# Kernel tuning notes

Measured on AMD Instinct MI355X. Metric: run time of the kernel, lower is better.

The kernel has to match this reference:

```python
import jax, jax.numpy as jnp
from jax import lax
import numpy as np

D_MODEL = 1024
BATCH = 8
SEQ = 2048
DEPTH = 2
DEC_BATCH = 128
DEC_SEQ = 4
PAST_LEN = 16384

MLSTM_WIDTH = D_MODEL // 2
MLSTM_HEADS = 4
MLSTM_DH = MLSTM_WIDTH // MLSTM_HEADS
MLSTM_CHUNK = 64
SGU_WIDTH = D_MODEL // 4
SGU_HEADS = 4
SGU_DH = SGU_WIDTH // SGU_HEADS
SGU_CHUNK = 128
POOL_WIDTH = D_MODEL - MLSTM_WIDTH - SGU_WIDTH
POOL_WINDOWS = (2, 4, 8, 16)
POOL_GROUPS = len(POOL_WINDOWS)
POOL_DG = POOL_WIDTH // POOL_GROUPS
POOL_BUF = max(POOL_WINDOWS) - 1
PEER_HEADS = 8
PEER_NKEYS = 128
PEER_EXPERTS = PEER_NKEYS ** 2
PEER_TOPK = 16
PEER_DQ = 256
PEER_DK = PEER_DQ // 2
PEER_BLOCK = 128
ALPHA = (2 * DEPTH) ** 0.25
BETA = (8 * DEPTH) ** -0.25
LN_EPS = 1e-5
IN_COLS = 4 * MLSTM_WIDTH + 2 * MLSTM_HEADS + 2 * SGU_WIDTH + POOL_WIDTH
IN_SPLITS = [int(s) for s in np.cumsum([MLSTM_WIDTH] * 4 + [2 * MLSTM_HEADS] + [SGU_WIDTH] * 2 + [POOL_WIDTH])[:-1]]


def layer_norm(x, g, b, eps=LN_EPS):
    xf = x.astype(jnp.float32)
    mu = xf.mean(-1, keepdims=True)
    var = jnp.mean(jnp.square(xf - mu), -1, keepdims=True)
    return ((xf - mu) * lax.rsqrt(var + eps) * g + b).astype(x.dtype)


def mlstm_chunk(state, q, k, v, ig, lf):
    C, n, m = state
    L = q.shape[1]
    b = jnp.cumsum(lf, axis=1)
    causal = jnp.tril(jnp.ones((L, L), bool))
    dlog = b[:, :, None, :] - b[:, None, :, :] + ig[:, None, :, :]
    dlog = jnp.where(causal[None, :, :, None], dlog, -jnp.inf)
    inter = b + m[:, None, :]
    m_t = jnp.maximum(inter, dlog.max(axis=2))
    w_intra = jnp.exp(dlog - m_t[:, :, None, :])
    w_inter = jnp.exp(inter - m_t)
    a = w_intra * jnp.einsum('bthd,bshd->btsh', q, k)
    num = jnp.einsum('btsh,bshd->bthd', a, v) + w_inter[..., None] * jnp.einsum('bhvk,bthk->bthv', C, q)
    den = a.sum(2) + w_inter * jnp.einsum('bhk,bthk->bth', n, q)
    h = num / jnp.maximum(jnp.abs(den), jnp.exp(-m_t))[..., None]
    b_end = b[:, -1]
    dend = b_end[:, None, :] - b + ig
    m_new = jnp.maximum(b_end + m, dend.max(1))
    wc = jnp.exp(dend - m_new[:, None, :])
    dec = jnp.exp(b_end + m - m_new)
    C_new = dec[..., None, None] * C + jnp.einsum('bsh,bshv,bshk->bhvk', wc, v, k)
    n_new = dec[..., None] * n + jnp.einsum('bsh,bshk->bhk', wc, k)
    return (C_new, n_new, m_new), h


def mlstm_scan(state, q, k, v, ig, lf):
    B, T, H, Dh = q.shape
    lc = MLSTM_CHUNK if T % MLSTM_CHUNK == 0 else T
    nc = T // lc

    def to_chunks(a):
        return jnp.moveaxis(a.reshape((B, nc, lc) + a.shape[2:]), 1, 0)

    def step(carry, xs):
        return mlstm_chunk(carry, *xs)

    state, h = lax.scan(step, state, tuple(to_chunks(a) for a in (q, k, v, ig, lf)))
    return state, jnp.moveaxis(h, 0, 1).reshape(B, T, H, Dh)


def pool_mix(p_in, buf, pos0, w_pool, pool_scale):
    B, T, C = p_in.shape
    P = buf.shape[1]
    wmax = max(POOL_WINDOWS)
    xcat = jnp.concatenate([buf.astype(p_in.dtype), p_in], axis=1)
    xpad = jnp.concatenate([jnp.zeros((B, wmax, C), jnp.float32), xcat.astype(jnp.float32)], axis=1)
    cs = jnp.cumsum(xpad, axis=1)
    pos = pos0 + jnp.arange(T)
    start = wmax + P
    outs = []
    for gi, w in enumerate(POOL_WINDOWS):
        sl = slice(gi * POOL_DG, (gi + 1) * POOL_DG)
        wsum = cs[:, start:start + T, sl] - cs[:, start - w:start - w + T, sl]
        cnt = jnp.minimum(pos + 1, w).astype(jnp.float32)[None, :, None]
        outs.append(wsum / cnt - xpad[:, start:start + T, sl])
    pooled = jnp.stack(outs, axis=2)
    y = jnp.einsum('btgd,gde->btge', pooled, w_pool.astype(jnp.float32)).reshape(B, T, C) * pool_scale
    return y.astype(p_in.dtype), xcat[:, -POOL_BUF:]


def token_mixers(xm, mstate, pool_buf, pos0, w_in, b_gate, mh_g, sgu_g, sgu_b, w_s, b_s, w_pool, pool_scale, w_o):
    B, T, _ = xm.shape
    f32 = jnp.float32
    proj = jnp.einsum('btd,de->bte', xm, w_in)
    q, k, v, o, gates, u_s, v_s, p_in = jnp.split(proj, IN_SPLITS, axis=-1)
    hd = lambda a: a.reshape(B, T, MLSTM_HEADS, MLSTM_DH).astype(f32)
    gates = gates.astype(f32) + b_gate
    ig = gates[..., :MLSTM_HEADS]
    lf = jax.nn.log_sigmoid(gates[..., MLSTM_HEADS:])
    mstate, h = mlstm_scan(mstate, hd(q) * MLSTM_DH ** -0.5, hd(k), hd(v), ig, lf)
    h = layer_norm(h, mh_g.reshape(MLSTM_HEADS, MLSTM_DH), 0.0).reshape(B, T, MLSTM_WIDTH)
    y_a = (jax.nn.sigmoid(o.astype(f32)) * h).astype(xm.dtype)
    lc = min(T, SGU_CHUNK)
    vn = layer_norm(v_s.reshape(B, T, SGU_HEADS, SGU_DH), sgu_g.reshape(SGU_HEADS, SGU_DH), sgu_b.reshape(SGU_HEADS, SGU_DH))
    ws = jnp.where(jnp.tril(jnp.ones((lc, lc), bool)), w_s[:, :lc, :lc], 0.0)
    vc = vn.reshape(B, T // lc, lc, SGU_HEADS, SGU_DH)
    mix = jnp.einsum('gts,bcsgd->bctgd', ws, vc) + jnp.swapaxes(b_s[:, :lc], 0, 1)[:, :, None]
    y_b = u_s * mix.reshape(B, T, SGU_WIDTH).astype(xm.dtype)
    y_c, pool_buf = pool_mix(p_in, pool_buf, pos0, w_pool, pool_scale)
    y = jnp.einsum('bte,ed->btd', jnp.concatenate([y_a, y_b, y_c], axis=-1), w_o)
    return y, mstate, pool_buf, vn.reshape(B, T, SGU_WIDTH)


def peer(xm, w_pq, peer_keys, peer_u, peer_v):
    B, T, D = xm.shape
    n = B * T
    x2 = xm.reshape(n, D)
    q = jnp.einsum('nd,de->ne', x2, w_pq).reshape(n, PEER_HEADS, 2, PEER_DK)
    s = jnp.einsum('nhpd,hpkd->nhpk', q, peer_keys).astype(jnp.float32)
    s1, i1 = lax.top_k(s[:, :, 0], PEER_TOPK)
    s2, i2 = lax.top_k(s[:, :, 1], PEER_TOPK)
    cand = (s1[..., :, None] + s2[..., None, :]).reshape(n, PEER_HEADS, PEER_TOPK ** 2)
    cidx = (i1[..., :, None] * PEER_NKEYS + i2[..., None, :]).reshape(n, PEER_HEADS, PEER_TOPK ** 2)
    top_s, top_pos = lax.top_k(cand, PEER_TOPK)
    idx = jnp.take_along_axis(cidx, top_pos, axis=-1)
    g = jax.nn.softmax(top_s, axis=-1)
    pad = (-n) % PEER_BLOCK
    nb = (n + pad) // PEER_BLOCK
    xb = jnp.pad(x2, ((0, pad), (0, 0))).reshape(nb, PEER_BLOCK, D)
    ib = jnp.pad(idx, ((0, pad), (0, 0), (0, 0))).reshape(nb, PEER_BLOCK, PEER_HEADS, PEER_TOPK)
    gb = jnp.pad(g, ((0, pad), (0, 0), (0, 0))).reshape(nb, PEER_BLOCK, PEER_HEADS, PEER_TOPK)

    def expert_block(args):
        xk, ik, gk = args
        act = jax.nn.gelu(jnp.einsum('nd,nhkd->nhk', xk, peer_u[ik]).astype(jnp.float32), approximate=False)
        coef = (gk * act).astype(xk.dtype)
        return jnp.einsum('nhk,nhkd->nd', coef, peer_v[ik])

    out = lax.map(expert_block, (xb, ib, gb)).reshape(nb * PEER_BLOCK, D)[:n]
    return out.reshape(B, T, D)


def trunk_layer(x, c, mstate, pool_buf, pos0, w_ada, b_ada, w_in, b_gate, mh_g, sgu_g, sgu_b, w_s, b_s,
                w_pool, pool_scale, w_o, ln1_g, ln1_b, w_pq, peer_keys, peer_u, peer_v, ln2_g, ln2_b):
    ada = jnp.einsum('bd,de->be', jax.nn.silu(c), w_ada) + b_ada
    sh1, sc1, g1, sh2, sc2, g2 = jnp.split(ada[:, None, :], 6, axis=-1)
    y, mstate, pool_buf, v_rows = token_mixers(x * (1 + sc1) + sh1, mstate, pool_buf, pos0, w_in, b_gate, mh_g,
                                               sgu_g, sgu_b, w_s, b_s, w_pool, pool_scale, w_o)
    x = layer_norm(ALPHA * x + g1 * y, ln1_g, ln1_b)
    y = peer(x * (1 + sc2) + sh2, w_pq, peer_keys, peer_u, peer_v)
    x = layer_norm(ALPHA * x + g2 * y, ln2_g, ln2_b)
    return x, mstate, pool_buf, v_rows


def setup_inputs(seed: int = 0) -> dict:
    key = jax.random.key(seed)
    ks = iter(jax.random.split(key, 32))
    f32 = jnp.float32
    nrm = lambda shape, s: jax.random.normal(next(ks), shape, f32) * s
    D = D_MODEL
    H = MLSTM_HEADS
    fbias = jnp.broadcast_to(jnp.linspace(3.0, 6.0, H), (DEPTH, H))
    b_gate = jnp.concatenate([jnp.zeros((DEPTH, H), f32), fbias], axis=-1)
    return {
        'x_prompt': nrm((BATCH, SEQ, D), 1.0),
        'x_sample': nrm((DEC_BATCH, DEC_SEQ, D), 1.0),
        'state_mlstm_C': nrm((DEPTH, DEC_BATCH, H, MLSTM_DH, MLSTM_DH), 0.1),
        'state_mlstm_n': nrm((DEPTH, DEC_BATCH, H, MLSTM_DH), 0.5),
        'state_mlstm_m': nrm((DEPTH, DEC_BATCH, H), 0.5),
        'state_pool': nrm((DEPTH, DEC_BATCH, POOL_BUF, POOL_WIDTH), 1.0),
        'c_prompt': nrm((BATCH, D), 1.0),
        'c_sample': nrm((DEC_BATCH, D), 1.0),
        'w_ada': nrm((DEPTH, D, 6 * D), 0.5 * D ** -0.5),
        'b_ada': nrm((DEPTH, 6 * D), 0.01),
        'w_in': nrm((DEPTH, D, IN_COLS), D ** -0.5),
        'b_gate': b_gate + nrm((DEPTH, 2 * H), 0.1),
        'mh_g': 1.0 + nrm((DEPTH, MLSTM_WIDTH), 0.01),
        'sgu_g': 1.0 + nrm((DEPTH, SGU_WIDTH), 0.01),
        'sgu_b': nrm((DEPTH, SGU_WIDTH), 0.01),
        'w_s': nrm((DEPTH, SGU_HEADS, SGU_CHUNK, SGU_CHUNK), SGU_CHUNK ** -0.5),
        'b_s': 1.0 + nrm((DEPTH, SGU_HEADS, SGU_CHUNK), 0.01),
        'w_pool': nrm((DEPTH, POOL_GROUPS, POOL_DG, POOL_DG), POOL_DG ** -0.5),
        'pool_scale': 1.0 + nrm((DEPTH, POOL_WIDTH), 0.01),
        'w_o': nrm((DEPTH, D, D), BETA * D ** -0.5),
        'ln1_g': 1.0 + nrm((DEPTH, D), 0.01),
        'ln1_b': nrm((DEPTH, D), 0.01),
        'w_pq': nrm((DEPTH, D, PEER_HEADS * PEER_DQ), D ** -0.5),
        'peer_keys': nrm((DEPTH, PEER_HEADS, 2, PEER_NKEYS, PEER_DK), PEER_DK ** -0.5),
        'peer_u': nrm((DEPTH, PEER_EXPERTS, D), D ** -0.5),
        'peer_v': nrm((DEPTH, PEER_EXPERTS, D), BETA * PEER_HEADS ** -0.5),
        'ln2_g': 1.0 + nrm((DEPTH, D), 0.01),
        'ln2_b': nrm((DEPTH, D), 0.01),
    }


def reference(x_prompt, x_sample, state_mlstm_C, state_mlstm_n, state_mlstm_m, state_pool, c_prompt, c_sample,
              w_ada, b_ada, w_in, b_gate, mh_g, sgu_g, sgu_b, w_s, b_s, w_pool, pool_scale, w_o, ln1_g, ln1_b,
              w_pq, peer_keys, peer_u, peer_v, ln2_g, ln2_b):
    f32 = jnp.float32
    Bp = x_prompt.shape[0]
    xp, xs = x_prompt, x_sample
    pC, pn, pm, pp, sC, sn, sm, sp, sv = ([] for _ in range(9))
    for l in range(DEPTH):
        lp = (w_ada[l], b_ada[l], w_in[l], b_gate[l], mh_g[l], sgu_g[l], sgu_b[l], w_s[l], b_s[l], w_pool[l],
              pool_scale[l], w_o[l], ln1_g[l], ln1_b[l], w_pq[l], peer_keys[l], peer_u[l], peer_v[l], ln2_g[l], ln2_b[l])
# ... rest of the reference not shown
```

## Files before the change

### kernel.hip

```cpp
#include <hip/hip_runtime.h>
#include <hip/hip_cooperative_groups.h>
#include <cstdio>
#include <cstdint>
namespace cg = cooperative_groups;

typedef unsigned short bf16_t;
typedef __attribute__((ext_vector_type(8))) short bf16x8;
typedef __attribute__((ext_vector_type(16))) float f32x16;
typedef __attribute__((ext_vector_type(2))) __bf16 bf2_t;
typedef __attribute__((ext_vector_type(2))) float f32x2;
#define DI __device__ __forceinline__
#define MFMA32(a, b, c) __builtin_amdgcn_mfma_f32_32x32x16_bf16((a), (b), (c), 0, 0, 0)

constexpr int NP = 16384, NS = 512, NT = 16896;
constexpr int NIN = 2944;
constexpr int FS = 776;
constexpr float ALPHA = 1.4142135623730951f;
constexpr float LN_EPS = 1e-5f;
constexpr int CHS = 129 * 128;

struct Params {
  const float *x_prompt, *x_sample, *stC, *stN, *stM, *stPool, *c_prompt, *c_sample;
  const float *w_ada, *b_ada, *w_in, *b_gate, *mh_g, *sgu_g, *sgu_b, *w_s, *b_s, *w_pool, *pool_scale, *w_o,
      *ln1_g, *ln1_b, *w_pq, *peer_keys, *peer_u, *peer_v, *ln2_g, *ln2_b;
// ... 128 lines not shown
      int it = it0;
      if ((G & 7) == 0 && G >= 512) {
        const int x = it0 & 7, slot = it0 >> 3;
        if (slot >= 54) continue;
        it = ((slot / 9) * 8 + x) * 9 + slot % 9;
      }
      const int l = it / 216, rem = it % 216, cb = rem / 9, rg = rem % 9;
      float acc[64];
#pragma unroll
      for (int i = 0; i < 64; ++i) acc[i] = 0.f;
      for (int half = 0; half < 2; ++half) {
#pragma unroll
        for (int q = 0; q < 16; ++q) {
          const int row = rg * 16 + q, rowc = row < 136 ? row : 135;
          const float* cp = (rowc < 8 ? p.c_prompt + rowc * 1024 : p.c_sample + (rowc - 8) * 1024) + half * 512;
          const float m = row < 136 ? 1.f : 0.f;
#pragma unroll
          for (int j = 0; j < 2; ++j) { const float c = cp[tid + 256 * j]; S[(tid + 256 * j) * 16 + q] = m * c / (1.f + __expf(-c)); }
        }
        __syncthreads();
        const float* wp = p.w_ada + ((size_t)l * 1024 + half * 512 + w * 128) * 6144 + cb * 256 + lane * 4;
        const float* sp = S + w * 128 * 16;
#pragma unroll 8
        for (int kk = 0; kk < 128; ++kk) {
          const float4 wv = *(const float4*)(wp + (size_t)kk * 6144);
#pragma unroll
          for (int q4 = 0; q4 < 4; ++q4) {
            const float4 s4 = *(const float4*)(sp + kk * 16 + q4 * 4);
            acc[(q4 * 4 + 0) * 4 + 0] += s4.x * wv.x; acc[(q4 * 4 + 0) * 4 + 1] += s4.x * wv.y; acc[(q4 * 4 + 0) * 4 + 2] += s4.x * wv.z; acc[(q4 * 4 + 0) * 4 + 3] += s4.x * wv.w;
            acc[(q4 * 4 + 1) * 4 + 0] += s4.y * wv.x; acc[(q4 * 4 + 1) * 4 + 1] += s4.y * wv.y; acc[(q4 * 4 + 1) * 4 + 2] += s4.y * wv.z; acc[(q4 * 4 + 1) * 4 + 3] += s4.y * wv.w;
            acc[(q4 * 4 + 2) * 4 + 0] += s4.z * wv.x; acc[(q4 * 4 + 2) * 4 + 1] += s4.z * wv.y; acc[(q4 * 4 + 2) * 4 + 2] += s4.z * wv.z; acc[(q4 * 4 + 2) * 4 + 3] += s4.z * wv.w;
            acc[(q4 * 4 + 3) * 4 + 0] += s4.w * wv.x; acc[(q4 * 4 + 3) * 4 + 1] += s4.w * wv.y; acc[(q4 * 4 + 3) * 4 + 2] += s4.w * wv.z; acc[(q4 * 4 + 3) * 4 + 3] += s4.w * wv.w;
          }
        }
        __syncthreads();
      }
      const float4 bb = *(const float4*)(p.b_ada + l * 6144 + cb * 256 + lane * 4);
#pragma unroll
      for (int pass = 0; pass < 2; ++pass) {
#pragma unroll
        for (int j = 0; j < 32; ++j) S[(w * 32 + j) * 64 + lane] = acc[pass * 32 + j];
        __syncthreads();
#pragma unroll
        for (int rr = 0; rr < 2; ++rr) {
          const int r = 2 * w + rr, row = rg * 16 + pass * 8 + r;
          float o[4];
#pragma unroll
          for (int c = 0; c < 4; ++c) o[c] = S[(0 * 32 + r * 4 + c) * 64 + lane] + S[(1 * 32 + r * 4 + c) * 64 + lane] + S[(2 * 32 + r * 4 + c) * 64 + lane] + S[(3 * 32 + r * 4 + c) * 64 + lane];
          if (row < 136) *(float4*)(p.ada + ((size_t)l * 136 + row) * 6144 + cb * 256 + lane * 4) = make_float4(o[0] + bb.x, o[1] + bb.y, o[2] + bb.z, o[3] + bb.w);
        }
        __syncthreads();
      }
    }
  };
  auto do_transposes = [&]() __attribute__((always_inline)) {
    float* T = (float*)smem;
    for (int it = bidx(); it < 3008; it += G) {
      const int l = it / 1504; int j = it % 1504;
      const float* src; bf16_t* dst; int ldsrc, kind;
      if (j < 736) { kind = 0; src = p.w_in + (size_t)l * 1024 * 2824; ldsrc = 2824; dst = p.WinT + (size_t)l * NIN * 1024; }
      else if (j < 992) { j -= 736; kind = 1; src = p.w_o + (size_t)l * 1024 * 1024; ldsrc = 1024; dst = p.WoT + (size_t)l * 1024 * 1024; }
      else { j -= 992; kind = 2; src = p.w_pq + (size_t)l * 1024 * 2048; ldsrc = 2048; dst = p.WpqT + (size_t)l * 2048 * 1024; }
      const int nt = j >> 4, kt = j & 15;
      const int tn = tid & 63, tk0 = tid >> 6;
      const int n = nt * 64 + tn;
      int e = n;
      if (kind == 0) e = n < 2048 ? n : (n < 2816 ? n + 8 : (n < 2824 ? 2048 + (n - 2816) : -1));
#pragma unroll
      for (int i = 0; i < 16; ++i) { const int k = tk0 + 4 * i; T[k * 65 + tn] = e >= 0 ? src[(size_t)(kt * 64 + k) * ldsrc + e] : 0.f; }
      __syncthreads();
      const int nn = tid >> 2, kq = (tid & 3) * 16;
      unsigned pk[8];
#pragma unroll
      for (int q = 0; q < 8; ++q) pk[q] = pack2(T[(kq + 2 * q) * 65 + nn], T[(kq + 2 * q + 1) * 65 + nn]);
      uint4* d4 = (uint4*)(dst + (size_t)(nt * 64 + nn) * 1024 + kt * 64 + kq);
      d4[0] = make_uint4(pk[0], pk[1], pk[2], pk[3]);
      d4[1] = make_uint4(pk[4], pk[5], pk[6], pk[7]);
      __syncthreads();
    }
  };
  auto do_quant = [&]() __attribute__((always_inline)) {
    const size_t nk8 = 524288 / 8;
    for (size_t i = (size_t)bidx() * 256 + tid; i < nk8; i += (size_t)G * 256) {
      const float* s = p.peer_keys + i * 8;
      const float4 a = ((const float4*)s)[0], b = ((const float4*)s)[1];
      *(uint4*)(p.keysb + i * 8) = make_uint4(pack2(a.x, a.y), pack2(a.z, a.w), pack2(b.x, b.y), pack2(b.z, b.w));
    }
    const int lane = tid & 63, w = tid >> 6;
    for (int row0 = (bidx() * 4 + w) * 2; row0 < 65536; row0 += G * 8) {
      float v[2][16];
#pragma unroll
      for (int r = 0; r < 2; ++r) {
        const int row = row0 + r; const int tab = row >> 15, le = row & 32767;
        const float* src = (tab ? p.peer_v : p.peer_u) + (size_t)le * 1024 + lane * 16;
        ld8f(src, v[r]); ld8f(src + 8, v[r] + 8);
      }
#pragma unroll
      for (int r = 0; r < 2; ++r) {
        const int row = row0 + r; const int tab = row >> 15, le = row & 32767, l = le >> 14, e = le & 16383;
        float m = 0.f;
#pragma unroll
        for (int j = 0; j < 16; ++j) m = fmaxf(m, fabsf(v[r][j]));
        m = wmax(m);
        unsigned wd[4];
        if (tab == 0) {
          const float inv = m > 0.f ? 127.f / m : 0.f;
#pragma unroll
          for (int q = 0; q < 4; ++q) {
            const int q0 = (int)rintf(v[r][4 * q] * inv), q1 = (int)rintf(v[r][4 * q + 1] * inv), q2 = (int)rintf(v[r][4 * q + 2] * inv), q3 = (int)rintf(v[r][4 * q + 3] * inv);
            wd[q] = (unsigned)(q0 & 255) | ((unsigned)(q1 & 255) << 8) | ((unsigned)(q2 & 255) << 16) | ((unsigned)(q3 & 255) << 24);
          }
          if (lane == 0) p.uscale[le] = m * (1.f / 127.f);
        } else {
          const float inv = m > 0.f ? 400.f / m : 0.f;
#pragma unroll
          for (int q = 0; q < 4; ++q) {
            int pk = __builtin_amdgcn_cvt_pk_fp8_f32(v[r][4 * q] * inv, v[r][4 * q + 1] * inv, 0, false);
            pk = __builtin_amdgcn_cvt_pk_fp8_f32(v[r][4 * q + 2] * inv, v[r][4 * q + 3] * inv, pk, true);
            wd[q] = (unsigned)pk;
          }
          if (lane == 0) p.vscale[le] = m * (1.f / 400.f);
        }
        unsigned char* dst = (tab ? p.Vq : p.Uq) + (((size_t)(l * 8 + (lane >> 3)) * 16384 + e) << 7) + (lane & 7) * 16;
        *(uint4*)dst = make_uint4(wd[0], wd[1], wd[2], wd[3]);
      }
    }
  };
  if ((bidx() / (gridDim.x >> 1)) & 1) { do_quant(); do_transposes(); do_ada(); }
  else { do_ada(); do_transposes(); do_quant(); }
}

DI void mod_store(bf16_t* dst, const float* x, const float* sc, const float* sh) {
  float s[8], t[8], o[8];
  ld8f(sc, s); ld8f(sh, t);
#pragma unroll
  for (int j = 0; j < 8; ++j) o[j] = x[j] * (1.f + s[j]) + t[j];
  *(uint4*)dst = pack8(o);
}

DI void phase1(const Params& p) {
  const int tid = tidx(), lane = tid & 63, w = tid >> 6;
  for (int tok = bidx() * 4 + w; tok < NT; tok += gridDim.x * 4) {
    const float* xr = tok < NP ? p.x_prompt + (size_t)tok * 1024 : p.x_sample + (size_t)(tok - NP) * 1024;
    const float* ad = p.ada + (size_t)cond_row(tok) * 6144;
#pragma unroll
    for (int hf = 0; hf < 2; ++hf) {
      const int c = hf * 512 + lane * 8;
      float x[8]; ld8f(xr + c, x);
      mod_store(p.hbf + (size_t)tok * 1024 + c, x, ad + 1024 + c, ad + c);
    }
  }
}

DI void tile_decode(int u, int NTL, int& mt, int& nt) {
  const int per_mg = 8 * NTL;
  const int mg = u / per_mg; int v = u - mg * per_mg;
  const int rm = min(8, 132 - 8 * mg);
  int ng = 0;
  for (;;) { const int cn = min(8, NTL - 8 * ng); const int sz = rm * cn; if (v < sz) { mt = 8 * mg + v / cn; nt = 8 * ng + v % cn; return; } v -= sz; ++ng; }
}
template <class Epi>
DI void gemm_phase(const bf16_t* A, const bf16_t* Bt, int NTL, char* smem, const Epi& epi) {
  const int T = 132 * NTL, G = gridDim.x, bx = bidx();
  if ((G & 7) == 0) {
    const int x = bx & 7, slot = bx >> 3, per = G >> 3;
    const int lo = (int)(((long long)T * x) >> 3), hi = (int)(((long long)T * (x + 1)) >> 3);
    for (int u = lo + slot; u < hi; u += per) { int mt, nt; tile_decode(u, NTL, mt, nt); gemm128(A, Bt, mt * 128, nt * 128, smem, epi); }
  } else {
    for (int t = bx; t < T; t += G) { const int mt = t / NTL, nt = t % NTL; gemm128(A, Bt, mt * 128, nt * 128, smem, epi); }
  }
}

struct EpiA {
  const Params& p; const float* bg;
  DI void operator()(int row4, int col, float v0, float v1, float v2, float v3) const {
    if (col < 2048) {
      const float s = col < 512 ? 0.08838834764831845f : 1.f;
      bf16_t* q = p.qkvo + (size_t)row4 * 2048 + col;
      if (!(col >= 1024 && col < 1536 && row4 < NP)) {
        q[0] = (bf16_t)f2bf(v0 * s); q[2048] = (bf16_t)f2bf(v1 * s); q[4096] = (bf16_t)f2bf(v2 * s); q[6144] = (bf16_t)f2bf(v3 * s);
      }
      if (col >= 512 && col < 1536 && row4 < NP) {
        int cc = col - 512; bf16_t* T = cc < 512 ? p.KT : p.VT; cc &= 511;
        const int hh = cc >> 7, d = cc & 127, b = row4 >> 11, t = row4 & 2047;
        *(uint2*)(T + ((size_t)((b * 4 + hh) * 128 + d)) * 2048 + t) = make_uint2(pack2(v0, v1), pack2(v2, v3));
      }
    } else if (col < 2816) {
      float* f = p.F + (size_t)row4 * FS + (col - 2048);
      f[0] = v0; f[FS] = v1; f[2 * FS] = v2; f[3 * FS] = v3;
    } else if (col < 2824) {
      const int g = col - 2816; const float bb = bg[g];
      float* f = p.F + (size_t)row4 * FS + 768 + g;
      f[0] = v0 + bb; f[FS] = v1 + bb; f[2 * FS] = v2 + bb; f[3 * FS] = v3 + bb;
    }
  }
};
DI void phaseA(const Params& p, int l, char* smem) {
  const bf16_t* Bt = p.WinT + (size_t)l * NIN * 1024;
  EpiA epi{p, p.b_gate + l * 8};
  gemm_phase(p.hbf, Bt, 23, smem, epi);
}

struct EpiC {
  const Params& p; const float* adaL; int l;
  DI void operator()(int row4, int col, float v0, float v1, float v2, float v3) const {
    const float* xr = (l == 0) ? (row4 < NP ? p.x_prompt + (size_t)row4 * 1024 : p.x_sample + (size_t)(row4 - NP) * 1024)
                               : p.XZ + (size_t)row4 * 1024;
    const float g1 = adaL[(size_t)cond_row(row4) * 6144 + 2048 + col];
    const float x0 = xr[col], x1 = xr[1024 + col], x2 = xr[2048 + col], x3 = xr[3072 + col];
    float* z = p.XZ + (size_t)row4 * 1024 + col;
    z[0] = ALPHA * x0 + g1 * v0; z[1024] = ALPHA * x1 + g1 * v1; z[2048] = ALPHA * x2 + g1 * v2; z[3072] = ALPHA * x3 + g1 * v3;
  }
};
DI void phaseC(const Params& p, int l, char* smem) {
  const bf16_t* Bt = p.WoT + (size_t)l * 1024 * 1024;
  EpiC epi{p, p.ada + (size_t)l * 136 * 6144, l};
  gemm_phase(p.hbf, Bt, 8, smem, epi);
}

struct EpiE {
  const Params& p;
  DI void operator()(int row4, int col, float v0, float v1, float v2, float v3) const {
    bf16_t* q = p.qkvo + (size_t)row4 * 2048 + col;
    q[0] = (bf16_t)f2bf(v0); q[2048] = (bf16_t)f2bf(v1); q[4096] = (bf16_t)f2bf(v2); q[6144] = (bf16_t)f2bf(v3);
  }
};
DI void phaseE(const Params& p, int l, char* smem) {
  const bf16_t* Bt = p.WpqT + (size_t)l * 2048 * 1024;
  EpiE epi{p};
  gemm_phase(p.hbf, Bt, 16, smem, epi);
}

DI void phaseD(const Params& p, int l) {
  const int tid = tidx(), lane = tid & 63, w = tid >> 6;
  const float* adaL = p.ada + (size_t)l * 136 * 6144;
  const float* g = p.ln1_g + l * 1024; const float* bta = p.ln1_b + l * 1024;
  for (int tok = bidx() * 4 + w; tok < NT; tok += gridDim.x * 4) {
    float* zr = p.XZ + (size_t)tok * 1024;
    const int c0 = lane * 8, c1 = 512 + lane * 8;
    float z[16]; ld8f(zr + c0, z); ld8f(zr + c1, z + 8);
    float s = 0.f;
#pragma unroll
    for (int j = 0; j < 16; ++j) s += z[j];
    const float mu = wsum(s) * (1.f / 1024.f);
    float q = 0.f;
#pragma unroll
    for (int j = 0; j < 16; ++j) { const float d = z[j] - mu; q += d * d; }
    const float rstd = rsqrtf(wsum(q) * (1.f / 1024.f) + LN_EPS);
    float gg[16], bb[16];
    ld8f(g + c0, gg); ld8f(g + c1, gg + 8); ld8f(bta + c0, bb); ld8f(bta + c1, bb + 8);
#pragma unroll
    for (int j = 0; j < 16; ++j) z[j] = (z[j] - mu) * rstd * gg[j] + bb[j];
    st8f(zr + c0, z); st8f(zr + c1, z + 8);
    const float* ad = adaL + (size_t)cond_row(tok) * 6144;
    float sc[16], sh[16], hv[16];
    ld8f(ad + 4096 + c0, sc); ld8f(ad + 4096 + c1, sc + 8); ld8f(ad + 3072 + c0, sh); ld8f(ad + 3072 + c1, sh + 8);
    float hm = 0.f;
#pragma unroll
    for (int j = 0; j < 16; ++j) { hv[j] = z[j] * (1.f + sc[j]) + sh[j]; hm = fmaxf(hm, fabsf(hv[j])); }
    *(uint4*)(p.hbf + (size_t)tok * 1024 + c0) = pack8(hv);
    *(uint4*)(p.hbf + (size_t)tok * 1024 + c1) = pack8(hv + 8);
    hm = wmax(hm);
    const float hinv = hm > 0.f ? 127.f / hm : 0.f;
    unsigned qw[4];
#pragma unroll
    for (int q = 0; q < 4; ++q) {
      const int q0 = (int)rintf(hv[4 * q] * hinv), q1 = (int)rintf(hv[4 * q + 1] * hinv), q2 = (int)rintf(hv[4 * q + 2] * hinv), q3 = (int)rintf(hv[4 * q + 3] * hinv);
      qw[q] = (unsigned)(q0 & 255) | ((unsigned)(q1 & 255) << 8) | ((unsigned)(q2 & 255) << 16) | ((unsigned)(q3 & 255) << 24);
    }
    *(uint2*)(p.xq + (size_t)tok * 1024 + c0) = make_uint2(qw[0], qw[1]);
    *(uint2*)(p.xq + (size_t)tok * 1024 + c1) = make_uint2(qw[2], qw[3]);
    if (lane == 0) p.xscale[tok] = hm * (1.f / 127.f);
  }
}

DI void mlstm_i(const Params& p, int l, int item, char* smem) {
  const int tid = tidx(), lane = tid & 63, w = tid >> 6, r = lane & 31, h = lane >> 5;
  const int bh = item >> 5, c = item & 31, b = bh >> 2, hh = bh & 3;
  const int tok0 = b * 2048 + c * 64;
  float* wc = (float*)smem;
  bf16_t* Vs = (bf16_t*)(smem + 256);
  bf16_t* Ks = Vs + 128 * 72;
  {
#pragma unroll
    for (int i = 0; i < 4; ++i) {
      const int pc = tid + 256 * i, row = pc >> 3, cc = (pc & 7) * 8;
      *(uint4*)(Vs + row * 72 + cc) = *(const uint4*)(p.VT + ((size_t)(bh * 128 + row)) * 2048 + c * 64 + cc);
      *(uint4*)(Ks + row * 72 + cc) = *(const uint4*)(p.KT + ((size_t)(bh * 128 + row)) * 2048 + c * 64 + cc);
    }
  }
  if (w == 0) {
    const float* f = p.F + (size_t)(tok0 + lane) * FS + 768;
    const float gi = f[hh], gf = f[4 + hh];
    float x = logsigmoidf_(gf);
#pragma unroll
    for (int o = 1; o < 64; o <<= 1) { const float t = __shfl_up(x, o); if (lane >= o) x += t; }
    const float bend = __shfl(x, 63);
    const float dend = bend - x + gi;
    const float mloc = wmax(dend);
    wc[lane] = __expf(dend - mloc);
    if (lane == 0) { p.scal[(bh * 32 + c) * 2] = bend; p.scal[(bh * 32 + c) * 2 + 1] = mloc; }
  }
  __syncthreads();
  const int vi = w >> 1, ki = w & 1;
  f32x16 acc[2][2];
#pragma unroll
  for (int i = 0; i < 2; ++i)
#pragma unroll
    for (int j = 0; j < 2; ++j)
#pragma unroll
      for (int e = 0; e < 16; ++e) acc[i][j][e] = 0.f;
  const bf16_t* vt = Vs + (vi * 64 + r) * 72 + h * 8;
  const bf16_t* kt = Ks + (ki * 64 + r) * 72 + h * 8;
#pragma unroll
  for (int ks = 0; ks < 4; ++ks) {
    float wv[8];
#pragma unroll
    for (int j = 0; j < 8; ++j) wv[j] = wc[ks * 16 + h * 8 + j];
    bf16x8 a[2], bb[2];
#pragma unroll
    for (int i = 0; i < 2; ++i) {
      const uint4 u = *(const uint4*)(vt + i * 32 * 72 + ks * 16);
      float x[8]; unpack8(u, x);
#pragma unroll
      for (int j = 0; j < 8; ++j) x[j] *= wv[j];
      a[i] = __builtin_bit_cast(bf16x8, pack8(x));
    }
#pragma unroll
    for (int j = 0; j < 2; ++j) bb[j] = ld8(kt + j * 32 * 72 + ks * 16);
#pragma unroll
    for (int i = 0; i < 2; ++i)
#pragma unroll
      for (int j = 0; j < 2; ++j) acc[i][j] = MFMA32(a[i], bb[j], acc[i][j]);
  }
  float* ch = p.CH + (size_t)(bh * 32 + c) * CHS;
#pragma unroll
  for (int i = 0; i < 2; ++i)
#pragma unroll
    for (int j = 0; j < 2; ++j)
#pragma unroll
      for (int e = 0; e < 16; ++e) ch[(vi * 64 + i * 32 + crow(e, h)) * 128 + ki * 64 + j * 32 + r] = acc[i][j][e];
  if (tid < 128) {
    float s = 0.f;
#pragma unroll
    for (int q = 0; q < 8; ++q) {
      float x[8]; unpack8(*(const uint4*)(Ks + tid * 72 + q * 8), x);
#pragma unroll
      for (int j = 0; j < 8; ++j) s += wc[q * 8 + j] * x[j];
    }
    ch[128 * 128 + tid] = s;
  }
  __syncthreads();
}

DI void phaseB2(const Params& p, int l) {
  const int tid = tidx();
  for (int it = bidx(); it < 32 * 17; it += gridDim.x) {
    const int bh = it / 17, sl = it % 17;
    const int e4 = sl * 256 + tid;
    if (e4 >= 4128) continue;
    float m = 0.f;
    float4 C = make_float4(0.f, 0.f, 0.f, 0.f);
    float4* base = (float4*)(p.CH + (size_t)bh * 32 * CHS) + e4;
#pragma unroll 4
    for (int c = 0; c < 32; ++c) {
      const float bend = p.scal[(bh * 32 + c) * 2], mloc = p.scal[(bh * 32 + c) * 2 + 1];
      float4* q = base + (size_t)c * (CHS / 4);
      const float4 d = *q;
      *q = C;
      if (e4 == 0) p.mstart[bh * 32 + c] = m;
      const float mn = fmaxf(bend + m, mloc);
      const float dec = __expf(bend + m - mn), sc = __expf(mloc - mn);
      C.x = dec * C.x + sc * d.x; C.y = dec * C.y + sc * d.y; C.z = dec * C.z + sc * d.z; C.w = dec * C.w + sc * d.w;
      m = mn;
    }
    if (e4 < 4096) *((float4*)(p.out + O_CP + (size_t)(l * 32 + bh) * 16384) + e4) = C;
    else *((float4*)(p.out + O_NP + (size_t)(l * 32 + bh) * 128) + (e4 - 4096)) = C;
    if (e4 == 0) p.out[O_MP + l * 32 + bh] = m;
  }
}

DI void mlstm_iii(const Params& p, int l, int item, char* smem) {
  const int tid = tidx(), lane = tid & 63, w = tid >> 6, r = lane & 31, h = lane >> 5;
// ... 216 lines not shown
      float4 cn;
      cn.x = dec * cv.x + w0 * k4[0].x + w1 * k4[1].x + w2 * k4[2].x + w3 * k4[3].x;
      cn.y = dec * cv.y + w0 * k4[0].y + w1 * k4[1].y + w2 * k4[2].y + w3 * k4[3].y;
      cn.z = dec * cv.z + w0 * k4[0].z + w1 * k4[1].z + w2 * k4[2].z + w3 * k4[3].z;
      cn.w = dec * cv.w + w0 * k4[0].w + w1 * k4[1].w + w2 * k4[2].w + w3 * k4[3].w;
      *(float4*)(obase + vrow * 128) = cn;
      float r2[2];
#pragma unroll
      for (int jj = 0; jj < 2; ++jj) { const float x = pt[jj], y = pt[jj + 2]; r2[jj] = (bb4 ? y : x) + __shfl_xor(bb4 ? x : y, 16); }
      float r1 = (bb3 ? r2[1] : r2[0]) + __shfl_xor(bb3 ? r2[0] : r2[1], 8);
      r1 += __shfl_xor(r1, 4); r1 += __shfl_xor(r1, 2); r1 += __shfl_xor(r1, 1);
      if ((l5 & 7) == 0) hs[tsel * 128 + vrow] = (wint_t * r1 + a_t[0] * v0 + a_t[1] * v1 + a_t[2] * v2 + a_t[3] * v3) * invd_t;
    }
  }
  if (tid < 128) {
    float nn = dec * ns[tid];
#pragma unroll
    for (int s = 0; s < 4; ++s) nn += wcs[s] * ks[s * 128 + tid];
    p.out[O_NS + sidx * 128 + tid] = nn;
  }
  if (tid == 0) p.out[O_MS + sidx] = mnew;
  __syncthreads();
  {
    const int t = w;
    const float h0 = hs[t * 128 + lane], h1 = hs[t * 128 + 64 + lane];
    const float mu = wsum(h0 + h1) * (1.f / 128.f);
    const float d0 = h0 - mu, d1 = h1 - mu;
    const float rs = rsqrtf(wsum(d0 * d0 + d1 * d1) * (1.f / 128.f) + LN_EPS);
    const float* mg = p.mh_g + l * 512 + hh * 128;
    const bf16_t* op = p.qkvo + (size_t)(tok0 + t) * 2048 + 1536 + hh * 128;
    bf16_t* yp = p.hbf + (size_t)(tok0 + t) * 1024 + hh * 128;
    yp[lane] = (bf16_t)f2bf(sigmoidf_(bf2f(op[lane])) * d0 * rs * mg[lane]);
    yp[64 + lane] = (bf16_t)f2bf(sigmoidf_(bf2f(op[64 + lane])) * d1 * rs * mg[64 + lane]);
  }
  __syncthreads();
}

DI void sgu_prompt(const Params& p, int l, int item, char* smem) {
  const int tid = tidx(), lane = tid & 63, w = tid >> 6, r = lane & 31, h = lane >> 5;
  const int g = item & 3, bc = item >> 2;
  const int tok0 = bc * 128;
  bf16_t* Ws = (bf16_t*)smem;
  bf16_t* Vt = (bf16_t*)(smem + 34816);
  {
    const int s = tid >> 1, hf = tid & 1;
    const float* vp = p.F + (size_t)(tok0 + s) * FS + 256 + g * 64 + hf * 32;
    float x[32];
#pragma unroll
    for (int q = 0; q < 4; ++q) ld8f(vp + q * 8, x + q * 8);
    float sm = 0.f;
#pragma unroll
    for (int j = 0; j < 32; ++j) sm += x[j];
    sm += __shfl_xor(sm, 1);
    const float mu = sm * (1.f / 64.f);
    float q2 = 0.f;
#pragma unroll
    for (int j = 0; j < 32; ++j) { const float d = x[j] - mu; q2 += d * d; }
    q2 += __shfl_xor(q2, 1);
    const float rs = rsqrtf(q2 * (1.f / 64.f) + LN_EPS);
    const float* gp = p.sgu_g + l * 256 + g * 64 + hf * 32;
    const float* bp = p.sgu_b + l * 256 + g * 64 + hf * 32;
#pragma unroll
    for (int j = 0; j < 32; ++j) Vt[(hf * 32 + j) * 136 + s] = (bf16_t)f2bf((x[j] - mu) * rs * gp[j] + bp[j]);
  }
  {
    const float* wsp = p.w_s + (size_t)(l * 4 + g) * 16384;
#pragma unroll
    for (int i = 0; i < 16; ++i) {
      const int e4 = tid + 256 * i, t = e4 >> 5, s0 = (e4 & 31) * 4;
      const float4 v = *(const float4*)(wsp + t * 128 + s0);
      const float a0 = s0 <= t ? v.x : 0.f, a1 = s0 + 1 <= t ? v.y : 0.f, a2 = s0 + 2 <= t ? v.z : 0.f, a3 = s0 + 3 <= t ? v.w : 0.f;
      *(uint2*)(Ws + t * 136 + s0) = make_uint2(pack2(a0, a1), pack2(a2, a3));
    }
  }
  __syncthreads();
  f32x16 acc[2];
#pragma unroll
  for (int j = 0; j < 2; ++j)
#pragma unroll
    for (int e = 0; e < 16; ++e) acc[j][e] = 0.f;
#pragma unroll
  for (int ks = 0; ks < 8; ++ks) {
    const bf16x8 a = ld8(Ws + (w * 32 + r) * 136 + ks * 16 + h * 8);
#pragma unroll
    for (int j = 0; j < 2; ++j) { const bf16x8 bb = ld8(Vt + (j * 32 + r) * 136 + ks * 16 + h * 8); acc[j] = MFMA32(a, bb, acc[j]); }
  }
  const float* bsp = p.b_s + (l * 4 + g) * 128;
#pragma unroll
  for (int j = 0; j < 2; ++j)
#pragma unroll
    for (int e = 0; e < 16; ++e) {
      const int t = w * 32 + crow(e, h), d = j * 32 + r;
      const float u = p.F[(size_t)(tok0 + t) * FS + g * 64 + d];
      p.hbf[(size_t)(tok0 + t) * 1024 + 512 + g * 64 + d] = (bf16_t)f2bf(u * (acc[j][e] + bsp[t]));
    }
  __syncthreads();
}

DI void sgu_sample(const Params& p, int l, int b) {
  const int tid = tidx(), g = tid >> 6;
  const int tok0 = NP + b * 4;
  float vn[4];
  const float gg = p.sgu_g[l * 256 + tid], bb = p.sgu_b[l * 256 + tid];
#pragma unroll
  for (int t = 0; t < 4; ++t) {
    const float x = p.F[(size_t)(tok0 + t) * FS + 256 + tid];
    const float mu = wsum(x) * (1.f / 64.f);
    const float d = x - mu;
    const float rs = rsqrtf(wsum(d * d) * (1.f / 64.f) + LN_EPS);
    vn[t] = d * rs * gg + bb;
    p.out[O_SV + ((size_t)(l * 128 + b) * 4 + t) * 256 + tid] = vn[t];
  }
  const float* wsp = p.w_s + (size_t)(l * 4 + g) * 16384;
  const float* bsp = p.b_s + (l * 4 + g) * 128;
#pragma unroll
  for (int t = 0; t < 4; ++t) {
    float mix = bsp[t];
#pragma unroll
    for (int s = 0; s < 4; ++s) if (s <= t) mix += wsp[t * 128 + s] * vn[s];
    const float u = p.F[(size_t)(tok0 + t) * FS + tid];
    p.hbf[(size_t)(tok0 + t) * 1024 + 512 + tid] = (bf16_t)f2bf(u * mix);
  }
}

DI void pool_tail(const Params& p, int l, int tokbase, const float* P, int tid) {
  const int g = tid >> 6, e = tid & 63;
  float acc[16];
#pragma unroll
  for (int i = 0; i < 16; ++i) acc[i] = 0.f;
  const float* wp = p.w_pool + (size_t)(l * 4 + g) * 4096 + e;
#pragma unroll 4
  for (int d4 = 0; d4 < 16; ++d4) {
    const float w0 = wp[(d4 * 4) * 64], w1 = wp[(d4 * 4 + 1) * 64], w2 = wp[(d4 * 4 + 2) * 64], w3 = wp[(d4 * 4 + 3) * 64];
#pragma unroll
    for (int tt = 0; tt < 16; ++tt) {
      const float4 p4 = *(const float4*)(P + tt * 256 + g * 64 + d4 * 4);
      acc[tt] += p4.x * w0 + p4.y * w1 + p4.z * w2 + p4.w * w3;
    }
  }
  const float ps = p.pool_scale[l * 256 + tid];
#pragma unroll
  for (int tt = 0; tt < 16; ++tt) p.hbf[(size_t)(tokbase + tt) * 1024 + 768 + tid] = (bf16_t)f2bf(acc[tt] * ps);
}

DI void pool_prompt(const Params& p, int l, int item, char* smem) {
  const int tid = tidx();
  const int b = item >> 7, t0 = (item & 127) * 16;
  float* X = (float*)smem;
  float* P = X + 31 * 256;
#pragma unroll
  for (int i = 0; i < 31; ++i) { const int t = t0 - 15 + i; const int tc = t >= 0 ? t : 0; const float v = p.F[(size_t)(b * 2048 + tc) * FS + 512 + tid]; X[i * 256 + tid] = t >= 0 ? v : 0.f; }
  __syncthreads();
  const int g = tid >> 6, wsz = 2 << g;
  for (int tt = 0; tt < 16; ++tt) {
    float s = 0.f;
    for (int j = 0; j < wsz; ++j) s += X[(15 + tt - j) * 256 + tid];
    const int pos = t0 + tt;
    const float cnt = (float)(pos + 1 < wsz ? pos + 1 : wsz);
    P[tt * 256 + tid] = s / cnt - X[(15 + tt) * 256 + tid];
  }
  if (t0 == 2032)
    for (int tt = 1; tt < 16; ++tt) p.out[O_PP + ((size_t)(l * 8 + b) * 15 + (tt - 1)) * 256 + tid] = X[(15 + tt) * 256 + tid];
  __syncthreads();
  pool_tail(p, l, b * 2048 + t0, P, tid);
  __syncthreads();
}

DI void pool_sample(const Params& p, int l, int item, char* smem) {
  const int tid = tidx();
  const int b0 = item * 4;
  float* X = (float*)smem;
  float* P = X + 31 * 256;
  const int g = tid >> 6, wsz = 2 << g;
  for (int bi = 0; bi < 4; ++bi) {
    const int b = b0 + bi;
    for (int i = 0; i < 19; ++i)
      X[i * 256 + tid] = i < 15 ? p.stPool[((size_t)(l * 128 + b) * 15 + i) * 256 + tid] : p.F[(size_t)(NP + b * 4 + (i - 15)) * FS + 512 + tid];
    __syncthreads();
    for (int t = 0; t < 4; ++t) {
      float s = 0.f;
      for (int j = 0; j < wsz; ++j) s += X[(15 + t - j) * 256 + tid];
      P[(bi * 4 + t) * 256 + tid] = s / (float)wsz - X[(15 + t) * 256 + tid];
    }
    for (int i = 0; i < 15; ++i) p.out[O_PS + ((size_t)(l * 128 + b) * 15 + i) * 256 + tid] = X[(4 + i) * 256 + tid];
    __syncthreads();
  }
  pool_tail(p, l, NP + b0 * 4, P, tid);
  __syncthreads();
}

DI void phaseB1(const Params& p, int l, char* smem) {
  const int G = gridDim.x, bx = bidx();
  for (int it = bx; it < 512; it += G) mlstm_sample(p, l, it, smem);
  for (int it = (bx + 256) % G; it < 1024; it += G) mlstm_i(p, l, it, smem);
  for (int it = bx; it < 512; it += G) sgu_prompt(p, l, it, smem);
  for (int it = (bx + 128) % G; it < 128; it += G) sgu_sample(p, l, it);
  for (int it = bx; it < 1024; it += G) pool_prompt(p, l, it, smem);
  for (int it = (bx + 64) % G; it < 32; it += G) pool_sample(p, l, it, smem);
}

DI void phaseB3(const Params& p, int l, char* smem) {
  for (int it = bidx(); it < 1024; it += gridDim.x) mlstm_iii(p, l, it, smem);
}

__device__ const unsigned kCandWords[16] = {0x03020100u, 0x07060504u, 0x0b0a0908u, 0x0f0e0d0cu, 0x13121110u, 0x17161514u, 0x23222120u, 0x32313024u,
                                            0x42414033u, 0x61605150u, 0x90807170u, 0xd0c0b0a0u, 0xfffff0e0u, 0xffffffffu, 0xffffffffu, 0xffffffffu};

DI void ce_(int& a, int& b, bool desc) { const int hi = max(a, b), lo = min(a, b); a = desc ? hi : lo; b = desc ? lo : hi; }
DI void bitonic_sort16(int* v) {
#pragma unroll
  for (int k = 2; k <= 16; k <<= 1) {
#pragma unroll
    for (int j = k >> 1; j >= 1; j >>= 1) {
#pragma unroll
      for (int i = 0; i < 16; ++i) { const int l = i ^ j; if (l > i) ce_(v[i], v[l], (i & k) == 0); }
    }
  }
}
DI void bitonic_merge16(int* v) {
#pragma unroll
  for (int j = 8; j >= 1; j >>= 1) {
#pragma unroll
    for (int i = 0; i < 16; ++i) { const int l = i ^ j; if (l > i) ce_(v[i], v[l], true); }
  }
}

DI void phaseF(const Params& p, int l, char* smem) {
  const int tid = tidx(), lane = tid & 63, w = tid >> 6, r = lane & 31, h = lane >> 5;
  float* Sc = (float*)smem;
  float* ls = (float*)(smem + 33024);
  int* li = (int*)(smem + 41472);
  int* jp = (int*)(smem + 49920);
  for (int it = bidx(); it < 264 * 8; it += gridDim.x) {
    const int tile = it >> 3, hd = it & 7;
    const int tok0 = tile * 64;
    for (int pp = 0; pp < 2; ++pp) {
      f32x16 acc[2];
#pragma unroll
      for (int i = 0; i < 2; ++i)
#pragma unroll
        for (int e = 0; e < 16; ++e) acc[i][e] = 0.f;
      const bf16_t* qp = p.qkvo + (size_t)(tok0 + r) * 2048 + (hd * 2 + pp) * 128 + h * 8;
      const bf16_t* kp = p.keysb + ((size_t)((l * 8 + hd) * 2 + pp) * 128 + w * 32 + r) * 128 + h * 8;
#pragma unroll
      for (int ks = 0; ks < 8; ++ks) {
        const bf16x8 bb = ld8(kp + ks * 16);
#pragma unroll
        for (int i = 0; i < 2; ++i) { const bf16x8 a = ld8(qp + (size_t)i * 32 * 2048 + ks * 16); acc[i] = MFMA32(a, bb, acc[i]); }
      }
#pragma unroll
      for (int i = 0; i < 2; ++i)
#pragma unroll
        for (int e = 0; e < 16; ++e) Sc[(i * 32 + crow(e, h)) * 129 + w * 32 + r] = acc[i][e];
      __syncthreads();
      {
        const int row = tid >> 2, part = tid & 3;
        int va[16], vb[16];
#pragma unroll
        for (int j = 0; j < 16; ++j) {
          const int fa = __float_as_int(Sc[row * 129 + j * 4 + part]);
          const int ma = fa ^ ((fa >> 31) & 0x7fffffff);
          va[j] = (ma & ~127) | (127 - (j * 4 + part));
          const int fb = __float_as_int(Sc[row * 129 + (j + 16) * 4 + part]);
          const int mb = fb ^ ((fb >> 31) & 0x7fffffff);
          vb[j] = (mb & ~127) | (127 - ((j + 16) * 4 + part));
        }
        bitonic_sort16(va); bitonic_sort16(vb);
        int vc[16];
#pragma unroll
        for (int i = 0; i < 16; ++i) vc[i] = max(va[i], vb[15 - i]);
        bitonic_merge16(vc);
#pragma unroll
        for (int o = 1; o < 4; o <<= 1) {
          int vp[16];
#pragma unroll
          for (int i = 0; i < 16; ++i) vp[i] = (o == 1) ? dpp_xor1(vc[15 - i]) : dpp_xor2(vc[15 - i]);
#pragma unroll
          for (int i = 0; i < 16; ++i) vc[i] = max(vc[i], vp[i]);
          bitonic_merge16(vc);
        }
        if (part == 0) {
#pragma unroll
          for (int i = 0; i < 16; ++i) {
            const int mono = vc[i] & ~127;
            ls[row * 33 + pp * 16 + i] = __int_as_float(mono ^ ((mono >> 31) & 0x7fffffff));
            li[row * 33 + pp * 16 + i] = 127 - (vc[i] & 127);
          }
        }
      }
      __syncthreads();
    }
    {
      const int row = tid >> 2, part = tid & 3;
      int vc[16];
#pragma unroll
      for (int k = 0; k < 16; ++k) {
        const unsigned cw = kCandWords[k];
        const unsigned ij = (cw >> (8 * part)) & 0xffu;
        const int c = 4 * k + part;
        int key = (int)0x80000000;
        if (ij != 0xffu) {
          const float v = ls[row * 33 + (ij >> 4)] + ls[row * 33 + 16 + (ij & 15)];
          const int fb = __float_as_int(v);
          const int mono = fb ^ ((fb >> 31) & 0x7fffffff);
          key = (mono & ~63) | (63 - c);
        }
        vc[k] = key;
      }
      bitonic_sort16(vc);
#pragma unroll
      for (int o = 1; o < 4; o <<= 1) {
        int vp[16];
#pragma unroll
        for (int i = 0; i < 16; ++i) vp[i] = (o == 1) ? dpp_xor1(vc[15 - i]) : dpp_xor2(vc[15 - i]);
#pragma unroll
        for (int i = 0; i < 16; ++i) vc[i] = max(vc[i], vp[i]);
        bitonic_merge16(vc);
      }
      float sc[16];
      float sum = 0.f;
#pragma unroll
      for (int st = 0; st < 16; ++st) {
        const int mono = vc[st] & ~63;
        sc[st] = __int_as_float(mono ^ ((mono >> 31) & 0x7fffffff));
      }
      const float s0 = sc[0];
#pragma unroll
      for (int st = 0; st < 16; ++st) { sc[st] = __expf(sc[st] - s0); sum += sc[st]; }
      const float inv = 1.f / sum;
      int oid[4]; float og[4];
#pragma unroll
      for (int q = 0; q < 4; ++q) {
        const int kq = part == 0 ? vc[q] : (part == 1 ? vc[4 + q] : (part == 2 ? vc[8 + q] : vc[12 + q]));
        const float gq = part == 0 ? sc[q] : (part == 1 ? sc[4 + q] : (part == 2 ? sc[8 + q] : sc[12 + q]));
        const int c = 63 - (kq & 63);
        const unsigned ij = (kCandWords[c >> 2] >> (8 * (c & 3))) & 0xffu;
// ... 306 lines not shown
```

Baseline: 2.624 ms.

## Compute sample-token rows of out/PEER GEMMs with split-K 32x32 micro tiles

```diff
diff --git a/kernel.hip b/kernel.hip
--- a/kernel.hip
+++ b/kernel.hip
@@ -304,22 +304,50 @@
   }
 }
 
-DI void tile_decode(int u, int NTL, int& mt, int& nt) {
+DI void tile_decode(int u, int NTL, int MTL, int& mt, int& nt) {
   const int per_mg = 8 * NTL;
   const int mg = u / per_mg; int v = u - mg * per_mg;
-  const int rm = min(8, 132 - 8 * mg);
+  const int rm = min(8, MTL - 8 * mg);
   int ng = 0;
   for (;;) { const int cn = min(8, NTL - 8 * ng); const int sz = rm * cn; if (v < sz) { mt = 8 * mg + v / cn; nt = 8 * ng + v % cn; return; } v -= sz; ++ng; }
 }
 template <class Epi>
-DI void gemm_phase(const bf16_t* A, const bf16_t* Bt, int NTL, char* smem, const Epi& epi) {
-  const int T = 132 * NTL, G = gridDim.x, bx = bidx();
+DI void gemm_micro32(const bf16_t* __restrict__ A, const bf16_t* __restrict__ Bt, int m0, int n0, char* smem, const Epi& epi) {
+  const int tid = tidx(), lane = tid & 63, w = tid >> 6, r = lane & 31, h = lane >> 5;
+  float* red = (float*)smem;
+  f32x16 acc;
+#pragma unroll
+  for (int e = 0; e < 16; ++e) acc[e] = 0.f;
+  const bf16_t* ap = A + (size_t)(m0 + r) * 1024 + w * 256 + h * 8;
+  const bf16_t* bp = Bt + (size_t)(n0 + r) * 1024 + w * 256 + h * 8;
+#pragma unroll
+  for (int ks = 0; ks < 16; ++ks) { const bf16x8 a = ld8(ap + ks * 16); const bf16x8 b = ld8(bp + ks * 16); acc = MFMA32(a, b, acc); }
+  __syncthreads();
+#pragma unroll
+  for (int e = 0; e < 16; ++e) red[(w * 16 + e) * 64 + lane] = acc[e];
+  __syncthreads();
+  if (w == 0) {
+#pragma unroll
+    for (int e = 0; e < 16; ++e) acc[e] = red[e * 64 + lane] + red[(16 + e) * 64 + lane] + red[(32 + e) * 64 + lane] + red[(48 + e) * 64 + lane];
+#pragma unroll
+    for (int g = 0; g < 4; ++g) epi(m0 + 8 * g + 4 * h, n0 + r, acc[4 * g], acc[4 * g + 1], acc[4 * g + 2], acc[4 * g + 3]);
+  }
+}
+
+template <class Epi>
+DI void gemm_phase(const bf16_t* A, const bf16_t* Bt, int NTL, char* smem, const Epi& epi, bool micro_sample) {
+  const int MTL = micro_sample ? 128 : 132;
+  const int T = MTL * NTL, G = gridDim.x, bx = bidx();
   if ((G & 7) == 0) {
     const int x = bx & 7, slot = bx >> 3, per = G >> 3;
     const int lo = (int)(((long long)T * x) >> 3), hi = (int)(((long long)T * (x + 1)) >> 3);
-    for (int u = lo + slot; u < hi; u += per) { int mt, nt; tile_decode(u, NTL, mt, nt); gemm128(A, Bt, mt * 128, nt * 128, smem, epi); }
+    for (int u = lo + slot; u < hi; u += per) { int mt, nt; tile_decode(u, NTL, MTL, mt, nt); gemm128(A, Bt, mt * 128, nt * 128, smem, epi); }
   } else {
     for (int t = bx; t < T; t += G) { const int mt = t / NTL, nt = t % NTL; gemm128(A, Bt, mt * 128, nt * 128, smem, epi); }
+  }
+  if (micro_sample) {
+    const int NB = NTL * 4;
+    for (int t = bx; t < 16 * NB; t += G) { const int mb = t & 15, nb = t >> 4; gemm_micro32(A, Bt, NP + mb * 32, nb * 32, smem, epi); }
   }
 }
 
@@ -350,7 +378,7 @@
 DI void phaseA(const Params& p, int l, char* smem) {
   const bf16_t* Bt = p.WinT + (size_t)l * NIN * 1024;
   EpiA epi{p, p.b_gate + l * 8};
-  gemm_phase(p.hbf, Bt, 23, smem, epi);
+  gemm_phase(p.hbf, Bt, 23, smem, epi, false);
 }
 
 struct EpiC {
@@ -367,7 +395,7 @@
 DI void phaseC(const Params& p, int l, char* smem) {
   const bf16_t* Bt = p.WoT + (size_t)l * 1024 * 1024;
   EpiC epi{p, p.ada + (size_t)l * 136 * 6144, l};
-  gemm_phase(p.hbf, Bt, 8, smem, epi);
+  gemm_phase(p.hbf, Bt, 8, smem, epi, true);
 }
 
 struct EpiE {
@@ -380,7 +408,7 @@
 DI void phaseE(const Params& p, int l, char* smem) {
   const bf16_t* Bt = p.WpqT + (size_t)l * 2048 * 1024;
   EpiE epi{p};
-  gemm_phase(p.hbf, Bt, 16, smem, epi);
+  gemm_phase(p.hbf, Bt, 16, smem, epi, true);
 }
 
 DI void phaseD(const Params& p, int l) {
@@ -903,9 +931,11 @@
   for (int i = 0; i < 31; ++i) { const int t = t0 - 15 + i; const int tc = t >= 0 ? t : 0; const float v = p.F[(size_t)(b * 2048 + tc) * FS + 512 + tid]; X[i * 256 + tid] = t >= 0 ? v : 0.f; }
   __syncthreads();
   const int g = tid >> 6, wsz = 2 << g;
+#pragma unroll 4
   for (int tt = 0; tt < 16; ++tt) {
     float s = 0.f;
-    for (int j = 0; j < wsz; ++j) s += X[(15 + tt - j) * 256 + tid];
+#pragma unroll
+    for (int j = 0; j < 16; ++j) { const float xv = X[(15 + tt - j) * 256 + tid]; s += j < wsz ? xv : 0.f; }
     const int pos = t0 + tt;
     const float cnt = (float)(pos + 1 < wsz ? pos + 1 : wsz);
     P[tt * 256 + tid] = s / cnt - X[(15 + tt) * 256 + tid];
@@ -925,14 +955,18 @@
   const int g = tid >> 6, wsz = 2 << g;
   for (int bi = 0; bi < 4; ++bi) {
     const int b = b0 + bi;
+#pragma unroll
     for (int i = 0; i < 19; ++i)
       X[i * 256 + tid] = i < 15 ? p.stPool[((size_t)(l * 128 + b) * 15 + i) * 256 + tid] : p.F[(size_t)(NP + b * 4 + (i - 15)) * FS + 512 + tid];
     __syncthreads();
+#pragma unroll
     for (int t = 0; t < 4; ++t) {
       float s = 0.f;
-      for (int j = 0; j < wsz; ++j) s += X[(15 + t - j) * 256 + tid];
+#pragma unroll
+      for (int j = 0; j < 16; ++j) { const float xv = X[(15 + t - j) * 256 + tid]; s += j < wsz ? xv : 0.f; }
       P[(bi * 4 + t) * 256 + tid] = s / (float)wsz - X[(15 + t) * 256 + tid];
     }
+#pragma unroll
     for (int i = 0; i < 15; ++i) p.out[O_PS + ((size_t)(l * 128 + b) * 15 + i) * 256 + tid] = X[(4 + i) * 256 + tid];
     __syncthreads();
   }
```

Result: no change. 2.593 ms (-1.2%).
